# Optimization experiments

Measured on AMD Instinct MI355X. Metric: run time of the kernel, lower is better.

Reference implementation:

```python
import math
import jax
import jax.numpy as jnp
from jax import lax

D_MODEL = 1024
BATCH = 16
SEQ = 2048
DEPTH = 4
DEC_BATCH = 128
DEC_SEQ = 8
PAST_LEN = 8192
PAGE_SIZE = 128

N_MIXERS = 3
N_RWKV = (DEPTH + 2) // 3
N_MLA = (DEPTH + 1) // 3
N_MAMBA = DEPTH // 3

RW_HEAD = 64
RW_HEADS = D_MODEL // RW_HEAD
RW_DECAY_LORA = 64
RW_AAA_LORA = 64
RW_MV_LORA = 32
RW_GATE_LORA = 160
RW_LNX_EPS = 64e-5

MLA_HEADS = 16
MLA_Q_LORA = 512
MLA_KV_LORA = 256
MLA_NOPE = 64
MLA_ROPE = 32
MLA_V = 64
MLA_SCALE = 1.0 / math.sqrt(MLA_NOPE + MLA_ROPE)
ROPE_THETA = 10000.0
Q_BLOCK = 128

MB_INNER = 2 * D_MODEL
MB_HEAD = 64
MB_HEADS = MB_INNER // MB_HEAD
MB_GROUPS = 4
MB_STATE = 128
MB_CONV = 4
MB_CONV_DIM = MB_INNER + 2 * MB_GROUPS * MB_STATE
MB_IN_DIM = MB_INNER + MB_CONV_DIM + MB_HEADS
MB_CHUNK = 128

FFN_HIDDEN = 4 * D_MODEL
NORM_EPS = 1e-6
F32 = jnp.float32


def rmsnorm(x, g):
    xf = x.astype(F32)
    y = xf * lax.rsqrt(jnp.mean(xf * xf, axis=-1, keepdims=True) + NORM_EPS)
    return (y * g.astype(F32)).astype(x.dtype)


def rope(x, pos):
    half = MLA_ROPE // 2
    inv = ROPE_THETA ** (-jnp.arange(half, dtype=F32) / half)
    ang = pos.astype(F32)[:, None] * inv[None, :]
    shape = (pos.shape[0],) + (1,) * (x.ndim - 3) + (half,)
    cos = jnp.cos(ang).reshape(shape).astype(x.dtype)
    sin = jnp.sin(ang).reshape(shape).astype(x.dtype)
    x1, x2 = x[..., :half], x[..., half:]
    return jnp.concatenate([x1 * cos - x2 * sin, x2 * cos + x1 * sin], axis=-1)


def sqrelu_ffn(x, w1, w2):
    return jnp.square(jax.nn.relu(x @ w1)) @ w2


def _wkv_step(S, inp):
    r_t, w_t, k_t, v_t, a_t, b_t = inp
    sa = jnp.einsum('bhij,bhj->bhi', S, a_t)
    S = S * w_t[:, :, None, :] + sa[..., None] * b_t[:, :, None, :] + v_t[..., None] * k_t[:, :, None, :]
    return S, jnp.einsum('bhij,bhj->bhi', S, r_t)


def rwkv_mix(x, shift, wkv, v_first, vres, mu, w_rkv, w0, w1, w2, a0, a1, a2,
             g1, g2, k_k, k_a, r_k, lnx_w, lnx_b, w_o):
    b, t, c = x.shape
    hd = (b, t, RW_HEADS, RW_HEAD)
    x_prev = jnp.concatenate([shift[:, None].astype(x.dtype), x[:, :-1]], axis=1)
    xm = x[None] + (x_prev - x)[None] * mu[:, None, None, :]
    rkv = jnp.einsum('pbtc,pcd->pbtd', xm[:3], w_rkv)
    r, k, v = rkv[0], rkv[1], rkv[2]
    w_log = -jax.nn.softplus(-(w0 + jnp.tanh(xm[3] @ w1) @ w2)) - 0.5
    decay = jnp.exp(-jnp.exp(w_log.astype(F32)))
    if vres is None:
        v_first = v
    else:
        v0, v1, v2 = vres
        v = v + (v_first - v) * jax.nn.sigmoid(v0 + (xm[2] @ v1) @ v2)
    a = jax.nn.sigmoid(a0 + (xm[4] @ a1) @ a2)
    g = jax.nn.sigmoid(xm[5] @ g1) @ g2
    kk = (k * k_k).reshape(hd).astype(F32)
    kk = kk / jnp.maximum(jnp.linalg.norm(kk, axis=-1, keepdims=True), 1e-12)
    k = k * (1.0 + (a - 1.0) * k_a)
    rh, kh, vh, ah = [z.reshape(hd).astype(F32) for z in (r, k, v, a)]
    seq = tuple(jnp.moveaxis(z, 1, 0) for z in (rh, decay.reshape(hd), kh, vh, -kk, kk * ah))
    S, y = lax.scan(_wkv_step, wkv.astype(F32), seq)
    y = jnp.moveaxis(y, 0, 1)
    mean = jnp.mean(y, axis=-1, keepdims=True)
    var = jnp.mean(jnp.square(y - mean), axis=-1, keepdims=True)
    y = (y - mean) * lax.rsqrt(var + RW_LNX_EPS) * lnx_w.reshape(RW_HEADS, RW_HEAD) \
        + lnx_b.reshape(RW_HEADS, RW_HEAD)
    y = y + jnp.sum(rh * kh * r_k, axis=-1, keepdims=True) * vh
    out = (y.reshape(b, t, c).astype(x.dtype) * g) @ w_o
    return out, S, x[:, -1], v_first


def mla_project(x, pos, w_in, q_norm, kv_norm, w_uq, qn_norm, qr_norm, kr_norm):
    h = x @ w_in
    q_a = h[..., :MLA_Q_LORA]
    c_raw = h[..., MLA_Q_LORA:MLA_Q_LORA + MLA_KV_LORA]
    kp_raw = h[..., MLA_Q_LORA + MLA_KV_LORA:]
    q = jnp.einsum('btl,lhd->bthd', rmsnorm(q_a, q_norm), w_uq)
    q_nope = rmsnorm(q[..., :MLA_NOPE], qn_norm)
    q_pe = rope(rmsnorm(q[..., MLA_NOPE:], qr_norm), pos)
    c = rmsnorm(c_raw, kv_norm)
    k_pe = rope(rmsnorm(kp_raw, kr_norm), pos)
    return q_nope, q_pe, c, k_pe


def mla_keys(c, w_uk, kn_norm):
    return rmsnorm(jnp.einsum('...r,rhd->...hd', c, w_uk), kn_norm)


def mla_attend(q_nope, q_pe, k_nope, k_pe, c, mask, w_uv):
    s = jnp.einsum('bqhd,bkhd->bhqk', q_nope, k_nope) + jnp.einsum('bqhd,bkd->bhqk', q_pe, k_pe)
    s = jnp.where(mask, s.astype(F32) * MLA_SCALE, -jnp.inf)
    p = jax.nn.softmax(s, axis=-1).astype(c.dtype)
    o_lat = jnp.einsum('bhqk,bkr->bqhr', p, c)
    return jnp.einsum('bqhr,rhd->bqhd', o_lat, w_uv)


def mla_prompt(x, w_in, q_norm, kv_norm, w_uq, w_uk, w_uv, qn_norm, qr_norm, kn_norm, kr_norm, w_o):
    b, t, _ = x.shape
    pos = jnp.arange(t)
    qn, qp, c, kp = mla_project(x, pos, w_in, q_norm, kv_norm, w_uq, qn_norm, qr_norm, kr_norm)
    kn = mla_keys(c, w_uk, kn_norm)
    nb = t // Q_BLOCK
    qn_b = jnp.swapaxes(qn.reshape(b, nb, Q_BLOCK, MLA_HEADS, MLA_NOPE), 0, 1)
    qp_b = jnp.swapaxes(qp.reshape(b, nb, Q_BLOCK, MLA_HEADS, MLA_ROPE), 0, 1)
    kpos = jnp.arange(t)

    def block(args):
        qn_i, qp_i, i = args
        qpos = i * Q_BLOCK + jnp.arange(Q_BLOCK)
        return mla_attend(qn_i, qp_i, kn, kp, c, kpos[None, :] <= qpos[:, None], w_uv)

    o = lax.map(block, (qn_b, qp_b, jnp.arange(nb)))
    o = jnp.swapaxes(o, 0, 1).reshape(b, t, MLA_HEADS * MLA_V)
    return o @ w_o, c, kp


def mla_sample(x, pool_c, pool_kp, page_table, w_in, q_norm, kv_norm, w_uq, w_uk, w_uv,
               qn_norm, qr_norm, kn_norm, kr_norm, w_o):
    b, t, _ = x.shape
    pos = PAST_LEN + jnp.arange(t)
    qn, qp, c, kp = mla_project(x, pos, w_in, q_norm, kv_norm, w_uq, qn_norm, qr_norm, kr_norm)
    n_past = page_table.shape[1] * PAGE_SIZE
    mask = jnp.concatenate([jnp.ones((t, n_past), bool), jnp.tril(jnp.ones((t, t), bool))], axis=1)

    def one_seq(args):
        pt, qn_s, qp_s, c_s, kp_s = args
        c_all = jnp.concatenate([pool_c[pt].reshape(n_past, MLA_KV_LORA), c_s.astype(pool_c.dtype)], axis=0)
        kp_all = jnp.concatenate([pool_kp[pt].reshape(n_past, MLA_ROPE), kp_s.astype(pool_kp.dtype)], axis=0)
        kn_all = mla_keys(c_all, w_uk, kn_norm)
        return mla_attend(qn_s[None], qp_s[None], kn_all[None], kp_all[None], c_all[None], mask, w_uv)[0]

    o = lax.map(one_seq, (page_table, qn, qp, c, kp))
    return o.reshape(b, t, MLA_HEADS * MLA_V) @ w_o, c, kp


def ssd_scan(xh, dt, A, Bm, Cm, h0, chunk):
    b, t = xh.shape[0], xh.shape[1]
    nc = t // chunk
    r = MB_HEADS // MB_GROUPS

    def to_chunks(z):
        return jnp.moveaxis(z.reshape((b, nc, chunk) + z.shape[2:]), 1, 0)

    xc = to_chunks(xh.astype(F32).reshape(b, t, MB_GROUPS, r, MB_HEAD))
    dtc = to_chunks(dt.astype(F32).reshape(b, t, MB_GROUPS, r))
    Bc = to_chunks(Bm.astype(F32))
    Cc = to_chunks(Cm.astype(F32))
    a_gr = A.reshape(MB_GROUPS, r)
    causal = jnp.tril(jnp.ones((chunk, chunk), bool))[None, :, :, None, None]

    def step(h, inp):
        x_q, dt_q, b_q, c_q = inp
        acum = jnp.cumsum(dt_q * a_gr, axis=1)
        seg = acum[:, :, None] - acum[:, None, :]
        lmat = jnp.exp(jnp.where(causal, seg, -jnp.inf))
        xdt = x_q * dt_q[..., None]
        cb = jnp.einsum('bign,bjgn->bijg', c_q, b_q)
        y = jnp.einsum('bijgr,bjgrp->bigrp', cb[..., None] * lmat, xdt)
        y = y + jnp.einsum('bign,bgrpn->bigrp', c_q, h) * jnp.exp(acum)[..., None]
        to_end = jnp.exp(acum[:, -1:] - acum)
        h = h * jnp.exp(acum[:, -1])[..., None, None] \
            + jnp.einsum('bjgn,bjgrp->bgrpn', b_q, xdt * to_end[..., None])
        return h, y

    h, ys = lax.scan(step, h0.astype(F32).reshape(b, MB_GROUPS, r, MB_HEAD, MB_STATE), (xc, dtc, Bc, Cc))
    y = jnp.moveaxis(ys, 0, 1).reshape(b, t, MB_HEADS, MB_HEAD)
    return y, h.reshape(b, MB_HEADS, MB_HEAD, MB_STATE)


def mamba_mix(x, conv_state, ssm_state, w_in, conv_w, conv_b, dt_bias, a_log, d_skip, norm_w, w_o):
    b, t, _ = x.shape
    zxbcdt = x @ w_in
    z = zxbcdt[..., :MB_INNER]
    xbc = zxbcdt[..., MB_INNER:MB_INNER + MB_CONV_DIM]
    dt_raw = zxbcdt[..., MB_INNER + MB_CONV_DIM:]
    xpad = jnp.concatenate([conv_state.astype(xbc.dtype), xbc], axis=1)
    conv = conv_b + sum(xpad[:, j:j + t] * conv_w[j] for j in range(MB_CONV))
    xbc = jax.nn.silu(conv)
    new_conv = xpad[:, t:]
    gn = MB_GROUPS * MB_STATE
    xs = xbc[..., :MB_INNER].reshape(b, t, MB_HEADS, MB_HEAD)
    Bm = xbc[..., MB_INNER:MB_INNER + gn].reshape(b, t, MB_GROUPS, MB_STATE)
    Cm = xbc[..., MB_INNER + gn:].reshape(b, t, MB_GROUPS, MB_STATE)
# ... rest of the reference not shown
```

## Files before the change

kernel.hip:

```cpp
#include <hip/hip_runtime.h>
#include <cstdio>
#include <math.h>
#include <stdint.h>
#include <stddef.h>
#ifdef CPU_EMU
#define DEV inline
#else
#define DEV __device__ __forceinline__
#endif

namespace cfg {
#ifdef CFG_SMALL
constexpr int D = 128, BATCH = 2, SEQ = 32, DEPTH = 4, DB = 3, DS = 8, PAST = 64, PAGE = 16;
constexpr int RW_DL = 16, RW_AL = 16, RW_VL = 8, RW_GL = 24;
constexpr int MH = 2, QL = 64, KVL = 32;
constexpr int MB_GROUPS = 2;
#else
constexpr int D = 1024, BATCH = 16, SEQ = 2048, DEPTH = 4, DB = 128, DS = 8, PAST = 8192, PAGE = 128;
constexpr int RW_DL = 64, RW_AL = 64, RW_VL = 32, RW_GL = 160;
constexpr int MH = 16, QL = 512, KVL = 256;
constexpr int MB_GROUPS = 4;
#endif
constexpr int N_RWKV = (DEPTH + 2) / 3, N_MLA = (DEPTH + 1) / 3, N_MAMBA = DEPTH / 3;
constexpr int RH = 64, RHEADS = D / RH;
// ... 1581 lines not shown
            const size_t m0 = (size_t)b * SEQ + 128 * ck;
            int tl = tid; asm volatile("" : "+v"(tl));
            pg8::u32x4 xr[2];
#pragma unroll
            for (int q = 0; q < 2; ++q) { const int ci = tl + 512 * q; xr[q] = nx[q];
                *(LDSP pg8::u32x2*)(lds + SS_XIM + (ci >> 3) * SS_XR + (ci & 7) * 16) = (pg8::u32x2){xr[q].x, xr[q].y}; *(LDSP pg8::u32x2*)(lds + SS_XIM + (ci >> 3) * SS_XR + (ci & 7) * 16 + 8) = (pg8::u32x2){xr[q].z, xr[q].w}; }
#pragma unroll
            for (int q = 0; q < 4; ++q) { const int ci = tl + 512 * q;
                *(LDSP pg8::u32x4*)(lds + SS_BIM + (ci >> 4) * SS_BR + (ci & 15) * 16) = nB[q];
                *(LDSP pg8::u32x4*)(lds + SS_CIM + (ci >> 4) * SS_BR + (ci & 15) * 16) = nC[q]; }
            if (tl < 128) { tab[128 + tl] = ndt; tab[384 + tl] = ndt * Ah; }
            if (ck + 1 < SEQ / 128) SS_LOAD(ck + 1);
            __syncthreads();
            if (w == 0) {
                const float v0 = tab[384 + 2 * lane], v1 = tab[384 + 2 * lane + 1]; float s = v0 + v1;
#pragma unroll
                for (int o = 1; o < 64; o <<= 1) { const float u = __shfl_up(s, o); if (lane >= o) s += u; }
                tab[2 * lane] = s - v1; tab[2 * lane + 1] = s;
            }
            __syncthreads();
            const float alast = tab[127];
#pragma unroll
            for (int q = 0; q < 2; ++q) { const int ci = tl + 512 * q, row = ci >> 3; const float sc = __expf(alast - tab[row]) * tab[128 + row]; const unsigned xw[4] = {xr[q].x, xr[q].y, xr[q].z, xr[q].w}; unsigned ow[4];
#pragma unroll
                for (int e = 0; e < 4; ++e) ow[e] = pk2bf(__uint_as_float(xw[e] << 16) * sc, __uint_as_float(xw[e] & 0xffff0000u) * sc);
                *(LDSP pg8::u32x2*)(lds + SS_XSM + row * SS_XR + (ci & 7) * 16) = (pg8::u32x2){ow[0], ow[1]}; *(LDSP pg8::u32x2*)(lds + SS_XSM + row * SS_XR + (ci & 7) * 16 + 8) = (pg8::u32x2){ow[2], ow[3]}; }
            { int ln = lane; asm volatile("" : "+v"(ln)); const int a31 = ln & 31, a5 = ln >> 5;
              for (int tt = w; tt < 10; tt += 8) {
                int ib = tt < 1 ? 0 : (tt < 3 ? 1 : (tt < 6 ? 2 : 3)); const int jb = tt - (ib * (ib + 1)) / 2;
                f32x16_t ST;
#pragma unroll
                for (int r = 0; r < 16; ++r) ST[r] = 0.f;
#pragma unroll
                for (int s = 0; s < 8; ++s) { const bf16x8v a = *(const LDSP bf16x8v*)(lds + SS_BIM + (32 * jb + a31) * SS_BR + (16 * s + 8 * a5) * 2), bb = *(const LDSP bf16x8v*)(lds + SS_CIM + (32 * ib + a31) * SS_BR + (16 * s + 8 * a5) * 2);
                    ST = MFMA32(a, bb, ST); }
                const float ai = tab[32 * ib + a31];
#pragma unroll
                for (int g4 = 0; g4 < 4; ++g4) { const int jr = 32 * jb + 8 * g4 + 4 * a5; const pg8::f32x4 aj = *(const LDSP pg8::f32x4*)(tab + jr), dj = *(const LDSP pg8::f32x4*)(tab + 128 + jr);
#pragma unroll
                    for (int e = 0; e < 4; ++e) { const int jj = jr + e, ii = 32 * ib + a31; const float mv = jj <= ii ? ST[4 * g4 + e] * __expf(ai - aj[e]) * dj[e] : 0.f;
                        *(LDSP bf16_t*)(lds + SS_MTM + jj * SS_BR + ii * 2) = (bf16_t)(pk2bf(mv, 0.f) & 0xffffu); } }
              }
              const int nb = w >> 1, pb = w & 1;
#pragma unroll
              for (int r = 0; r < 16; ++r) *(LDSP bf16_t*)(lds + SS_HBM + (32 * nb + (r & 3) + 8 * (r >> 2) + 4 * a5) * SS_XR + (32 * pb + a31) * 2) = (bf16_t)(pk2bf(H[r], 0.f) & 0xffffu);
            }
            __syncthreads();
            { int ln = lane; asm volatile("" : "+v"(ln)); const int a31 = ln & 31, a5 = ln >> 5;
              const int pb = w & 1, ib = w >> 1, nb = w >> 1;
              f32x16_t Y;
#pragma unroll
              for (int r = 0; r < 16; ++r) Y[r] = 0.f;
#pragma unroll
              for (int s = 0; s < 8; ++s) { const bf16x8v a = ss_trfrag(lds + SS_HBM, SS_XR, 16 * s, 32 * pb, ln), bb = *(const LDSP bf16x8v*)(lds + SS_CIM + (32 * ib + a31) * SS_BR + (16 * s + 8 * a5) * 2);
                  Y = MFMA32(a, bb, Y); if (s & 1) __builtin_amdgcn_sched_barrier(0); }
              const float ei = __expf(tab[32 * ib + a31]);
#pragma unroll
              for (int r = 0; r < 16; ++r) Y[r] *= ei;
              for (int s = 0; s < 2 * (ib + 1); ++s) { const bf16x8v a = ss_trfrag(lds + SS_XIM, SS_XR, 16 * s, 32 * pb, ln), bb = ss_trfrag(lds + SS_MTM, SS_BR, 16 * s, 32 * ib, ln);
                  Y = MFMA32(a, bb, Y); }
              { const size_t mrow = m0 + 32 * ib + a31; float* yrow = fb.y + mrow * MB_INNER + hd * MB_HEAD + 32 * pb + 4 * a5;
#pragma unroll
                for (int g4 = 0; g4 < 4; ++g4) { const pg8::u32x2 xv = *(const LDSP pg8::u32x2*)(lds + SS_XIM + (32 * ib + a31) * SS_XR + (32 * pb + 8 * g4 + 4 * a5) * 2);
                    pg8::f32x4 o; o[0] = Y[4 * g4] + Dh * __uint_as_float(xv.x << 16); o[1] = Y[4 * g4 + 1] + Dh * __uint_as_float(xv.x & 0xffff0000u); o[2] = Y[4 * g4 + 2] + Dh * __uint_as_float(xv.y << 16); o[3] = Y[4 * g4 + 3] + Dh * __uint_as_float(xv.y & 0xffff0000u);
                    *(pg8::f32x4*)(yrow + 8 * g4) = o; } }
              const float dec = __expf(tab[127]);
#pragma unroll
              for (int r = 0; r < 16; ++r) H[r] *= dec;
#pragma unroll
              for (int s = 0; s < 8; ++s) { const bf16x8v a = ss_trfrag(lds + SS_BIM, SS_BR, 16 * s, 32 * nb, ln), bb = ss_trfrag(lds + SS_XSM, SS_XR, 16 * s, 32 * pb, ln);
                  H = MFMA32(a, bb, H); if (s & 1) __builtin_amdgcn_sched_barrier(0); }
            }
            __syncthreads();
        }
#undef SS_LOAD
        { const int nb = w >> 1, pb = w & 1; float* so = c.out + O_SSMP + (((size_t)j * BATCH + b) * MB_HEADS + hd) * MB_HEAD * MB_STATE;
#pragma unroll
          for (int r = 0; r < 16; ++r) so[(size_t)(32 * pb + l31) * MB_STATE + 32 * nb + (r & 3) + 8 * (r >> 2) + 4 * h5] = H[r]; }
    }
}
__device__ __forceinline__ void mb_scan_sample(const Ctx& c, const FastMb& fb, int l) {
    using namespace cfg; const int j = l / 3;
    const int tid = (int)tid_now(), p = tid >> 3, ns = tid & 7;
    for (int chain = blockIdx.x; chain < DB * MB_HEADS; chain += gridDim.x) {
        const int s = chain / MB_HEADS, hd = chain % MB_HEADS, g = hd / (MB_HEADS / MB_GROUPS);
        const float Ah = -expf(c.in[I_ALOG][j * MB_HEADS + hd]), Dh = c.in[I_BD][j * MB_HEADS + hd];
        const size_t so = ((((size_t)j * DB + s) * MB_HEADS + hd) * MB_HEAD + p) * MB_STATE + 16 * ns;
        float hs[16];
#pragma unroll
        for (int q = 0; q < 4; ++q) { const pg8::f32x4 v = *(const pg8::f32x4*)(c.in[I_SSM] + so + 4 * q); hs[4 * q] = v[0]; hs[4 * q + 1] = v[1]; hs[4 * q + 2] = v[2]; hs[4 * q + 3] = v[3]; }
        for (int t = 0; t < DS; ++t) {
            const size_t m = (size_t)MP + s * DS + t;
            const float dtv = fb.dt[m * MB_HEADS + hd], dA = expf(dtv * Ah), xv = bf2f(fb.xbcb[m * MB_CD + hd * MB_HEAD + p]), xdt = xv * dtv;
            const bf16_t* Bp = fb.xbcb + m * MB_CD + MB_INNER + g * MB_STATE + 16 * ns; const bf16_t* Cp = Bp + MB_GN;
            float yy = 0.f;
#pragma unroll
            for (int k = 0; k < 16; ++k) { hs[k] = hs[k] * dA + xdt * bf2f(Bp[k]); yy += bf2f(Cp[k]) * hs[k]; }
            yy += __shfl_xor(yy, 1); yy += __shfl_xor(yy, 2); yy += __shfl_xor(yy, 4);
            if (ns == 0) fb.y[m * MB_INNER + hd * MB_HEAD + p] = yy + Dh * xv;
        }
        float* oo = c.out + O_SSMS + so;
#pragma unroll
        for (int q = 0; q < 4; ++q) *(pg8::f32x4*)(oo + 4 * q) = (pg8::f32x4){hs[4 * q], hs[4 * q + 1], hs[4 * q + 2], hs[4 * q + 3]};
    }
}
constexpr int RC_RS = 144;
constexpr int RC_AT = 0, RC_RT = 4608, RC_BB = 9216, RC_KB = 13824, RC_BH = 18432, RC_KH = 23040, RC_VV = 27648, RC_UT = 32256, RC_GG = 36864;
constexpr int RC_SB = 41472;
constexpr int RC_NAK = 50688, RC_MRB = 53248, RC_MRK = 55808, RC_NS = 80;
constexpr int RC_NAB = 58368;
constexpr int RC_E = 62464;
constexpr int RC_YB = 70656;
constexpr int RC_GL = 78848, RC_BON = 79104, RC_VV2 = 79360, RC_GG2 = RC_VV2 + 4608, RC_END = RC_GG2 + 4608;
__device__ __forceinline__ bf16x8v rc_nat(const LDSP unsigned char* img, int stride, int row, int kofs) { return *(const LDSP bf16x8v*)(img + row * stride + kofs * 2); }
__device__ __forceinline__ int rc_row(int r, int h5) { return (r & 3) + 8 * (r >> 2) + 4 * h5; }
__device__ __forceinline__ void rc_st16(LDSP unsigned char* p, float v) { *(LDSP bf16_t*)p = (bf16_t)(pk2bf(v, 0.f) & 0xffffu); }


template <int S>
struct RcSub {
    static __device__ __forceinline__ void run(float (&acc)[32], const LDSP float* NAB, LDSP unsigned char* lds, int lane) {
        const float us = acc[S]; rc_st16(lds + RC_UT + S * RC_RS + lane * 2, us);
#pragma unroll
        for (int g4 = 0; g4 < 8; ++g4) { if (4 * g4 + 3 > S) { const pg8::f32x4 nv = *(const LDSP pg8::f32x4*)(NAB + S * 32 + 4 * g4);
#pragma unroll
            for (int e = 0; e < 4; ++e) { if (4 * g4 + e > S) acc[4 * g4 + e] = fmaf(nv[e], us, acc[4 * g4 + e]); } } }
        RcSub<S + 1>::run(acc, NAB, lds, lane);
    }
};
template <> struct RcSub<32> { static __device__ __forceinline__ void run(float (&)[32], const LDSP float*, LDSP unsigned char*, int) {} };

template <int J>
__device__ __forceinline__ void rw_scan_chunked(const Ctx& c, const FastRw& fr, LDSP unsigned char* lds) {
    using namespace cfg; constexpr int j = J;
    const int tid = (int)tid_now(), w = __builtin_amdgcn_readfirstlane(tid >> 6), lane = tid & 63, l31 = lane & 31, h5 = lane >> 5;
    LDSP float* Ef = (LDSP float*)(lds + RC_E); LDSP float* YB = (LDSP float*)(lds + RC_YB); LDSP float* GL = (LDSP float*)(lds + RC_GL); LDSP float* BON = (LDSP float*)(lds + RC_BON);
    LDSP float* NAB = (LDSP float*)(lds + RC_NAB);
    for (int chain = blockIdx.x; chain < NSEQ * RHEADS; chain += gridDim.x) {
        const int sq = chain / RHEADS, h = chain % RHEADS, T = seq_len(sq), m0 = seq_row0(sq), ch = h * RH + lane;
        const float p_w0 = c.in[I_W0][j * D + ch], p_a0 = c.in[I_A0][j * D + ch], p_kk = c.in[I_KK][j * D + ch], p_ka = c.in[I_KA][j * D + ch], p_rk = c.in[I_RK][(size_t)j * D + ch],
                    p_lnw = c.in[I_LNW][j * D + ch], p_lnb = c.in[I_LNB][j * D + ch], p_v0 = j > 0 ? c.in[I_V0][(j - 1) * D + ch] : 0.f;
        const int ib = (w >> 1) & 1, jb = w & 1;
        f32x16_t ST;
#pragma unroll
        for (int r = 0; r < 16; ++r) ST[r] = 0.f;
        if (w < 4 && sq >= BATCH) { const float* s0 = c.in[I_WKV] + (((size_t)j * DB + (sq - BATCH)) * RHEADS + h) * RH * RH;
#pragma unroll
            for (int r = 0; r < 16; ++r) ST[r] = s0[(size_t)(32 * ib + rc_row(r, h5)) * RH + 32 * jb + l31]; }
        const int nch = (T + 31) / 32;
        RwIn in[4];
#define RC_LOADIN(n) do { _Pragma("unroll") for (int q = 0; q < 4; ++q) { const int t_ = (n) * 32 + 4 * w + q; if (t_ < T) { const size_t m_ = (size_t)(m0 + t_); \
                const bf16_t* rk_ = fr.rkv + m_ * 3072 + ch; const bf16_t* lu_ = fr.lu + m_ * 4096 + ch; \
                in[q].r = rk_[0]; in[q].k = rk_[1024]; in[q].v = rk_[2048]; in[q].wp = lu_[0]; in[q].ap = lu_[1024]; in[q].g = lu_[2048]; in[q].vp = lu_[3072]; \
                in[q].vf = j > 0 ? fr.vf[m_ * D + ch] : 0.f; } } } while (0)
        __syncthreads();
        RC_LOADIN(0);
        for (int n = 0; n < nch; ++n) {
            const int tn = T - n * 32 < 32 ? T - n * 32 : 32;
            const int vvo = (n & 1) ? RC_VV2 : RC_VV, ggo = (n & 1) ? RC_GG2 : RC_GG, bno = (n & 1) ? 32 : 0;
            float q_r[4], q_k[4], q_a[4], q_b[4], q_e[4];
#pragma unroll
            for (int q = 0; q < 4; ++q) {
                const int tl = 4 * w + q, tg = n * 32 + tl;
                float r_ = 0.f, k2_ = 0.f, v_ = 0.f, a_ = 0.f, b_ = 0.f, e_ = 0.f, g_ = 0.f, bon_ = 0.f;
                if (tg < T) {
                    r_ = bf2f(in[q].r); const float k0_ = bf2f(in[q].k); v_ = bf2f(in[q].v);
                    e_ = 0.6065306597126334f * fsigmoid(p_w0 + bf2f(in[q].wp));
                    if (j == 0) fr.vf[(size_t)(m0 + tg) * D + ch] = v_; else v_ = v_ + (in[q].vf - v_) * fsigmoid(p_v0 + bf2f(in[q].vp));
                    const float as_ = fsigmoid(p_a0 + bf2f(in[q].ap)); float kk_ = k0_ * p_kk;
                    k2_ = k0_ * (1.0f + (as_ - 1.0f) * p_ka);
                    float n_ = red16(kk_ * kk_), e1_ = red16(r_ * k2_ * p_rk);
                    n_ = (rdl(n_, 0) + rdl(n_, 16)) + (rdl(n_, 32) + rdl(n_, 48)); bon_ = (rdl(e1_, 0) + rdl(e1_, 16)) + (rdl(e1_, 32) + rdl(e1_, 48));
                    kk_ *= __builtin_amdgcn_rcpf(fmaxf(__builtin_amdgcn_sqrtf(n_), 1e-12f));
                    a_ = -kk_; b_ = kk_ * as_; g_ = bf2f(in[q].g);
                }
                q_r[q] = r_; q_k[q] = k2_; q_a[q] = a_; q_b[q] = b_; q_e[q] = e_;
                Ef[tl * 64 + lane] = e_;
                rc_st16(lds + vvo + tl * RC_RS + lane * 2, v_); rc_st16(lds + ggo + tl * RC_RS + lane * 2, g_);
                if (lane == 0) BON[bno + tl] = bon_;
            }
            if (n + 1 < nch) RC_LOADIN(n + 1);
            if (w < 4) {
#pragma unroll
                for (int r = 0; r < 16; ++r) rc_st16(lds + RC_SB + (32 * ib + rc_row(r, h5)) * RC_RS + (32 * jb + l31) * 2, ST[r]);
            }
            __syncthreads();
            { float run = 0.f, base = 0.f;
#pragma unroll
              for (int s = 0; s < 32; ++s) { const float ev = Ef[s * 64 + lane]; if (s == 4 * w) base = run; run += ev; }
              const float cumL = run; float cum = base;
#pragma unroll
              for (int q = 0; q < 4; ++q) { const int tl = 4 * w + q; const float cprev = cum; cum += q_e[q];
                  const float gam = __expf(-cum), gamp = __expf(-cprev), ginv = __expf(cum), glr = __expf(cum - cumL);
                  rc_st16(lds + RC_AT + tl * RC_RS + lane * 2, q_a[q] * gamp); rc_st16(lds + RC_RT + tl * RC_RS + lane * 2, q_r[q] * gam);
                  rc_st16(lds + RC_BB + tl * RC_RS + lane * 2, q_b[q] * ginv); rc_st16(lds + RC_KB + tl * RC_RS + lane * 2, q_k[q] * ginv);
                  rc_st16(lds + RC_BH + tl * RC_RS + lane * 2, q_b[q] * glr); rc_st16(lds + RC_KH + tl * RC_RS + lane * 2, q_k[q] * glr); }
              if (w == 0) GL[lane] = __expf(-cumL); }
            __syncthreads();
            f32x16_t R1;
#pragma unroll
            for (int r = 0; r < 16; ++r) R1[r] = 0.f;
            { int ln = lane; asm volatile("" : "+v"(ln)); const int a31 = ln & 31, a5 = ln >> 5;
              if (w < 4) {
                  const int aoff = (w == 0) ? RC_BB : ((w < 2) ? RC_AT : RC_RT), boff = (w == 0) ? RC_AT : ((w & 1) ? RC_KB : RC_BB);
#pragma unroll
                  for (int ks = 0; ks < 4; ++ks) R1 = MFMA32(rc_nat(lds + aoff, RC_RS, a31, 16 * ks + 8 * a5), rc_nat(lds + boff, RC_RS, a31, 16 * ks + 8 * a5), R1);
#pragma unroll
                  for (int r = 0; r < 16; ++r) { const int rr = rc_row(r, a5), cc = a31;
                      if (w == 0) NAB[rr * 32 + cc] = (rr < cc) ? R1[r] : 0.f;
                      else { const bool keep = (w < 2) ? (cc < rr) : (cc <= rr); rc_st16(lds + (w == 1 ? RC_NAK : (w == 2 ? RC_MRB : RC_MRK)) + rr * RC_NS + cc * 2, keep ? R1[r] : 0.f); } }
              } else {
                  const int aoff = (w < 6) ? RC_AT : RC_RT, ibk = w & 1;
#pragma unroll
                  for (int ks = 0; ks < 4; ++ks) R1 = MFMA32(rc_nat(lds + aoff, RC_RS, a31, 16 * ks + 8 * a5), rc_nat(lds + RC_SB, RC_RS, 32 * ibk + a31, 16 * ks + 8 * a5), R1);
              } }
            __syncthreads();
            if (w == 4 || w == 5) { int ln = lane; asm volatile("" : "+v"(ln)); const int a31 = ln & 31, a5 = ln >> 5, ibk = w & 1;
#pragma unroll
                for (int ks = 0; ks < 2; ++ks) R1 = MFMA32(rc_nat(lds + RC_NAK, RC_NS, a31, 16 * ks + 8 * a5), ss_trfrag(lds + vvo, RC_RS, 16 * ks, 32 * ibk, ln), R1);
#pragma unroll
                for (int r = 0; r < 16; ++r) Ef[rc_row(r, a5) * 64 + 32 * ibk + a31] = R1[r]; }
            __syncthreads();
            if (w == 0) { float acc[32];
#pragma unroll
                for (int t = 0; t < 32; ++t) acc[t] = Ef[t * 64 + lane];
                RcSub<0>::run(acc, NAB, lds, lane); }
            __syncthreads();
            { int ln = lane; asm volatile("" : "+v"(ln)); const int a31 = ln & 31, a5 = ln >> 5;
              if (w >= 6) { const int ibk = w & 1;
#pragma unroll
                  for (int ks = 0; ks < 2; ++ks) { R1 = MFMA32(rc_nat(lds + RC_MRB, RC_NS, a31, 16 * ks + 8 * a5), ss_trfrag(lds + RC_UT, RC_RS, 16 * ks, 32 * ibk, ln), R1);
                                                   R1 = MFMA32(rc_nat(lds + RC_MRK, RC_NS, a31, 16 * ks + 8 * a5), ss_trfrag(lds + vvo, RC_RS, 16 * ks, 32 * ibk, ln), R1); }
#pragma unroll
                  for (int r = 0; r < 16; ++r) YB[rc_row(r, a5) * 64 + 32 * ibk + a31] = R1[r];
              } else if (w < 4) { const float gl = GL[32 * jb + a31];
#pragma unroll
                  for (int r = 0; r < 16; ++r) ST[r] *= gl;
#pragma unroll
                  for (int ks = 0; ks < 2; ++ks) { ST = MFMA32(ss_trfrag(lds + RC_UT, RC_RS, 16 * ks, 32 * ib, ln), ss_trfrag(lds + RC_BH, RC_RS, 16 * ks, 32 * jb, ln), ST);
                                                   ST = MFMA32(ss_trfrag(lds + vvo, RC_RS, 16 * ks, 32 * ib, ln), ss_trfrag(lds + RC_KH, RC_RS, 16 * ks, 32 * jb, ln), ST); } } }
            __syncthreads();
#pragma unroll
            for (int q = 0; q < 4; ++q) { const int tl = 4 * w + q; if (tl < tn) {
                const float y = YB[tl * 64 + lane], mean = wsum_dpp(y) * (1.0f / RH), d = y - mean, var = wsum_dpp(d * d) * (1.0f / RH);
                const float yn = d * __builtin_amdgcn_rsqf(var + LNX_EPS) * p_lnw + p_lnb;
                const float o = (yn + BON[bno + tl] * bf2f(*(const LDSP bf16_t*)(lds + vvo + tl * RC_RS + lane * 2))) * bf2f(*(const LDSP bf16_t*)(lds + ggo + tl * RC_RS + lane * 2));
                fr.yo[(size_t)(m0 + n * 32 + tl) * D + ch] = (bf16_t)(pk2bf(o, 0.f) & 0xffffu); } }
        }
#undef RC_LOADIN
        if (w < 4) { float* so = (sq < BATCH ? c.out + O_WKVP + (((size_t)j * BATCH + sq) * RHEADS + h) * RH * RH : c.out + O_WKVS + (((size_t)j * DB + (sq - BATCH)) * RHEADS + h) * RH * RH);
#pragma unroll
            for (int r = 0; r < 16; ++r) so[(size_t)(32 * ib + rc_row(r, h5)) * RH + 32 * jb + l31] = ST[r]; }
    }
}
template <int ACT, bool ACC>
__device__ __forceinline__ void gemm_dev(const float* __restrict__ A, int lda, const float* __restrict__ B, int ldb, float* C, int ldc, int M, int N, int K, unsigned short (*As)[40], unsigned short (*Bs)[40]) {
    const int tid = threadIdx.x, wave = tid >> 6, lane = tid & 63, wr = wave >> 1, wc = wave & 1, fr = lane & 15, fq = lane >> 4;
// ... 48 lines not shown
                }
    }
}

#define MRUN(ph, l) do { ph(c, l, gtid, gsz); xcd_barrier(bar); } while (0)
#define MGEMM(ACT, ACC, A, lda, B, ldb, C, ldc, M, N, K) do { gemm_dev<ACT, ACC>(A, lda, B, ldb, C, ldc, M, N, K, As, Bs); xcd_barrier(bar); } while (0)
#define KS_FFN 16
#define KS_1K 4
#define KS_MB 8
#ifndef ACC_KSPLIT
#define ACC_KSPLIT 1
#endif
#ifndef FFN_DOWN_KSPLIT
#define FFN_DOWN_KSPLIT 1
#endif
#define GBAR() xcd_barrier(bar)
#ifndef PROBE_DUP
#define PROBE_DUP 0
#endif
#define DUP(bit, ...) do { __VA_ARGS__; if (PROBE_DUP & (1 << (bit))) { GBAR(); __VA_ARGS__; } } while (0)
#define GTID_NOW() ((size_t)blockIdx.x * 512 + tid_now())
#define GSZ_NOW() ((size_t)gridDim.x * 512)
#define GW_NOW() ((int)(blockIdx.x * 8 + (tid_now() >> 6)))
#define NGW_NOW() ((int)(gridDim.x * 8))
#define LANE_NOW() ((int)(tid_now() & 63))
#undef MRUN
#undef MGEMM
#define MRUN(ph, l) do { ph(c, l, GTID_NOW(), GSZ_NOW()); xcd_barrier(bar); } while (0)
#define MGEMM(ACT, ACC, A, lda, B, ldb, C, ldc, M, N, K) do { gemm_dev<ACT, ACC>(A, lda, B, ldb, C, ldc, M, N, K, (unsigned short (*)[40])dynlds, (unsigned short (*)[40])(dynlds + 128 * 40 * 2)); xcd_barrier(bar); } while (0)
extern __shared__ __attribute__((aligned(16))) unsigned char dynlds[];

struct MegaArgs { Ctx c; Fast f; FastMla fm; FastRw fr; FastMb fb; unsigned* bar; };
constexpr int LDS_STAGE = 0, LDS_XB = 163840 - 64, LDS_BYTES = 163840;
static_assert(SD_END <= LDS_XB && SS_END <= LDS_XB && RC_END <= LDS_XB, "LDS map");

template <int L>
__device__ __forceinline__ void layer_mix_naive(const Ctx& c, const XcdBarrier& bar) {
    using namespace cfg;
    constexpr int l = L, kind = L % 3, j = L / 3;
    MRUN(ph_norm_mix, l);
    if constexpr (kind == 0) {
        MRUN(ph_rw_mix, l);
        const float* W = c.in[I_WRKV] + (size_t)j * 3 * D * D;
        MGEMM(0, false, c.xm[0], D, W, D, c.r, D, MTOT, D, D);
        MGEMM(0, false, c.xm[1], D, W + (size_t)D * D, D, c.k, D, MTOT, D, D);
        MGEMM(0, false, c.xm[2], D, W + (size_t)2 * D * D, D, c.v, D, MTOT, D, D);
        MGEMM(1, false, c.xm[3], D, c.in[I_W1] + (size_t)j * D * RW_DL, RW_DL, c.hw, RW_DL, MTOT, RW_DL, D);
        MGEMM(0, false, c.hw, RW_DL, c.in[I_W2] + (size_t)j * RW_DL * D, D, c.wpre, D, MTOT, D, RW_DL);
        MGEMM(0, false, c.xm[4], D, c.in[I_A1] + (size_t)j * D * RW_AL, RW_AL, c.ha, RW_AL, MTOT, RW_AL, D);
        MGEMM(0, false, c.ha, RW_AL, c.in[I_A2] + (size_t)j * RW_AL * D, D, c.apre, D, MTOT, D, RW_AL);
        if constexpr (j > 0) {
            MGEMM(0, false, c.xm[2], D, c.in[I_V1] + (size_t)(j - 1) * D * RW_VL, RW_VL, c.hv, RW_VL, MTOT, RW_VL, D);
            MGEMM(0, false, c.hv, RW_VL, c.in[I_V2] + (size_t)(j - 1) * RW_VL * D, D, c.vpre, D, MTOT, D, RW_VL);
        }
        MGEMM(2, false, c.xm[5], D, c.in[I_G1] + (size_t)j * D * RW_GL, RW_GL, c.hg, RW_GL, MTOT, RW_GL, D);
        MGEMM(0, false, c.hg, RW_GL, c.in[I_G2] + (size_t)j * RW_GL * D, D, c.g, D, MTOT, D, RW_GL);
        MRUN(ph_rw_prep, l); MRUN(ph_rw_scan, l); MRUN(ph_rw_post, l);
        MGEMM(0, true, c.yo, D, c.in[I_RWO] + (size_t)j * D * D, D, c.x, D, MTOT, D, D);
    } else if constexpr (kind == 1) {
        MGEMM(0, false, c.xn, D, c.in[I_MWIN] + (size_t)j * D * MLA_IN, MLA_IN, c.mh, MLA_IN, MTOT, MLA_IN, D);
        MRUN(ph_mla_norm1, l);
        MGEMM(0, false, c.qan, QL, c.in[I_WUQ] + (size_t)j * QL * MH * QD, MH * QD, c.q, MH * QD, MTOT, MH * QD, QL);
        MGEMM(0, false, c.c, KVL, c.in[I_WUK] + (size_t)j * KVL * MH * NOPE, MH * NOPE, c.knr, MH * NOPE, MTOT, MH * NOPE, KVL);
        MGEMM(0, false, c.c, KVL, c.in[I_WUV] + (size_t)j * KVL * MH * VD, MH * VD, c.vv, MH * VD, MTOT, MH * VD, KVL);
        MRUN(ph_mla_norm2, l); MRUN(ph_mla_attn_prompt, l); MRUN(ph_mla_score_sample, l); MRUN(ph_mla_softmax_sample, l); MRUN(ph_mla_pv_sample, l); MRUN(ph_mla_out_sample, l);
        MGEMM(0, true, c.ao, MH * VD, c.in[I_MWO] + (size_t)j * MH * VD * D, D, c.x, D, MTOT, D, MH * VD);
    } else {
        MGEMM(0, false, c.xn, D, c.in[I_BWIN] + (size_t)j * D * MB_IN, MB_IN, c.zx, MB_IN, MTOT, MB_IN, D);
        MRUN(ph_mb_conv, l); MRUN(ph_mb_dt, l); MRUN(ph_mb_scan, l); MRUN(ph_mb_gate, l);
        MGEMM(0, true, c.yzn, MB_INNER, c.in[I_BWO] + (size_t)j * MB_INNER * D, D, c.x, D, MTOT, D, MB_INNER);
    }
}


template <int L>
__device__ __forceinline__ void layer_rwkv_fast(const Ctx& c, const Fast& f, const FastRw& fr, const XcdBarrier& bar, LDSP unsigned char* lds) {
    using namespace cfg;
    constexpr int l = L, j = L / 3;
    if (L > 0) { fold_sample_rows(c.x, f.slab, KS_FFN, GW_NOW(), NGW_NOW(), LANE_NOW()); GBAR(); }
    DUP(9, rw_mix_fast(c, fr, l, GW_NOW(), NGW_NOW(), LANE_NOW()));
    GBAR();
    DUP(7, { pg8::Order<RwSel> S; S.init(MP / 256, MS / 256, 16, D, 1, gridDim.x, blockIdx.x);
      pg8::gemm_phase(lds, pg8::Gemm{fr.xm, fr.wrkvt + (size_t)j * 4096 * D, D, D, (size_t)MTOT * D}, S, EpiRwkv{fr.rkv, fr.hb}); });
    GBAR();
    DUP(26, { pg8::Order<> S; S.init(MP / 256, MS / 256, 16, 384, 1, gridDim.x, blockIdx.x);
      pg8::gemm_phase(lds, pg8::Gemm{fr.hb, fr.lorat + (size_t)j * 4096 * 384, 384, 384, 0}, S, pg8::EpiBf16<0>{fr.lu, 4096}); });
    GBAR();
    DUP(2, rw_scan_chunked<j>(c, fr, lds));
    GBAR();
    { pg8::Order<> S; S.init(MP / 256, MS / 256, 4, D, KS_1K, gridDim.x, blockIdx.x);
      pg8::gemm_phase(lds, pg8::Gemm{fr.yo, fr.wot + (size_t)j * D * D, D, D, 0}, S, pg8::EpiAccF32{c.x, D, f.slab, MP / 256, MS / 256, KS_1K}); }
    if (PROBE_DUP & (1 << 26)) { GBAR(); pg8::Order<> S; S.init(MP / 256, MS / 256, 4, D, KS_1K, gridDim.x, blockIdx.x);
      pg8::gemm_phase(lds, pg8::Gemm{fr.yo, fr.wot + (size_t)j * D * D, D, D, 0}, S, pg8::EpiAccF32{c.hmid, D, f.slab + (size_t)16 * 16 * 65536, MP / 256, MS / 256, KS_1K}); }
    GBAR();
}

__device__ __forceinline__ void layer_mamba_fast(const Ctx& c, const Fast& f, const FastMb& fb, const XcdBarrier& bar, LDSP unsigned char* lds) {
    using namespace cfg;
    constexpr int l = 2, j = 0;
    norm_rows_bf16(c.x, c.in[I_NMIX] + l * D, f.xnb, f.slab, KS_FFN, GW_NOW(), NGW_NOW(), LANE_NOW());
    GBAR();
    DUP(8, { pg8::Order<> S; S.init(MP / 256, MS / 256, 21, D, 1, gridDim.x, blockIdx.x);
      pg8::gemm_phase(lds, pg8::Gemm{f.xnb, fb.wbint, D, D, 0}, S, EpiMamba{fb.zb, fb.xbcr, fb.dtraw}); });
    GBAR();
    DUP(12, mb_conv_fast(c, fb, l, GTID_NOW(), GSZ_NOW(), false));
    GBAR();
    DUP(6, mb_ssd_prompt(c, fb, l, lds); mb_scan_sample(c, fb, l));
    GBAR();
    DUP(13, mb_gate_fast(c, fb, fb.y, l, GW_NOW(), NGW_NOW(), LANE_NOW()));
    GBAR();
    { pg8::Order<> S; S.init(MP / 256, MS / 256, 4, MB_INNER, KS_MB, gridDim.x, blockIdx.x);
      pg8::gemm_phase(lds, pg8::Gemm{fb.yzn, fb.wbot, MB_INNER, MB_INNER, 0}, S, pg8::EpiAccF32{c.x, D, f.slab, MP / 256, MS / 256, KS_MB}); }
    if (PROBE_DUP & (1 << 28)) { GBAR(); pg8::Order<> S; S.init(MP / 256, MS / 256, 4, MB_INNER, KS_MB, gridDim.x, blockIdx.x);
      pg8::gemm_phase(lds, pg8::Gemm{fb.yzn, fb.wbot, MB_INNER, MB_INNER, 0}, S, pg8::EpiAccF32{c.hmid, D, f.slab + (size_t)16 * 16 * 65536, MP / 256, MS / 256, KS_MB}); }
    GBAR();
}

__device__ __forceinline__ void layer_mla_fast(const Ctx& c, const Fast& f, const FastMla& fm, const XcdBarrier& bar, LDSP unsigned char* lds) {
    using namespace cfg;
    constexpr int l = 1, j = 0;
    norm_rows_bf16(c.x, c.in[I_NMIX] + l * D, f.xnb, f.slab, KS_FFN, GW_NOW(), NGW_NOW(), LANE_NOW());
    GBAR();
    DUP(27, { pg8::Order<> S; S.init(MP / 256, MS / 256, 4, D, 1, gridDim.x, blockIdx.x);
      pg8::gemm_phase(lds, pg8::Gemm{f.xnb, fm.wint, D, D, 0}, S, pg8::EpiF32{fm.mh, 1024, 1024}); });
    GBAR();
    DUP(14, mla_norm1_fast(c, fm, j, GW_NOW(), NGW_NOW(), LANE_NOW()));
    GBAR();
    DUP(27, { pg8::Order<> S; S.init(MP / 256, MS / 256, (MH * QD) / 256, QL, 1, gridDim.x, blockIdx.x);
      pg8::gemm_phase(lds, pg8::Gemm{fm.qan, fm.wuqt, QL, QL, 0}, S, pg8::EpiBf16<0>{fm.qraw, MH * QD}); }
    { pg8::Order<> S; S.init(MP / 256, MS / 256, 4, KVL, 1, gridDim.x, blockIdx.x);
      pg8::gemm_phase(lds, pg8::Gemm{fm.cb, fm.wukvt, KVL, KVL, 0}, S, pg8::EpiBf16<0>{fm.kvraw, 2048}); }
    { pg8::Order<> S; S.init(4, 0, MTOT / 256, KVL, 1, gridDim.x, blockIdx.x);
      pg8::gemm_phase(lds, pg8::Gemm{fm.wukvt + (size_t)1024 * KVL, fm.cb, KVL, KVL, 0}, S, pg8::EpiBf16<0>{fm.vT, MTOT}); });
    GBAR();
    DUP(15, mla_norm2_fast(c, fm, j, GW_NOW(), NGW_NOW(), LANE_NOW()));
    GBAR();
    DUP(5, attn_prompt_fast(fm.qf, fm.knb, fm.kpb, fm.vT, fm.aob, lds));
    __syncthreads();
    DUP(4, mla_sample_decode(c, fm, fm.qs, fm.opart, fm.lpart, j, lds));
    GBAR();
    DUP(16, mla_sample_combine(c, fm, fm.opart, fm.lpart, j, lds));
    GBAR();
    { pg8::Order<> S; S.init(MP / 256, MS / 256, 4, D, KS_1K, gridDim.x, blockIdx.x);
      pg8::gemm_phase(lds, pg8::Gemm{fm.aob, fm.wot, D, D, 0}, S, pg8::EpiAccF32{c.x, D, f.slab, MP / 256, MS / 256, KS_1K}); }
    if (PROBE_DUP & (1 << 27)) { GBAR(); pg8::Order<> S; S.init(MP / 256, MS / 256, 4, D, KS_1K, gridDim.x, blockIdx.x);
      pg8::gemm_phase(lds, pg8::Gemm{fm.aob, fm.wot, D, D, 0}, S, pg8::EpiAccF32{c.hmid, D, f.slab + (size_t)16 * 16 * 65536, MP / 256, MS / 256, KS_1K}); }
    GBAR();
}

template <int L>
__device__ __forceinline__ void layer_ffn_fast(const Ctx& c, const Fast& f, const XcdBarrier& bar, LDSP unsigned char* lds) {
    using namespace cfg;
    norm_rows_bf16(c.x, c.in[I_NFFN] + L * D, f.xnb, f.slab, (L % 3 == 2) ? KS_MB : KS_1K, GW_NOW(), NGW_NOW(), LANE_NOW());
    GBAR();
    DUP(0, { pg8::Order<> S; S.init(MP / 256, MS / 256, FFN / 256, D, 1, gridDim.x, blockIdx.x);
      pg8::gemm_phase(lds, pg8::Gemm{f.xnb, f.w1t + (size_t)L * FFN * D, D, D, 0}, S, pg8::EpiBf16<3>{f.hmidb, FFN}); });
    GBAR();
    { pg8::Order<> S; S.init(MP / 256, MS / 256, D / 256, FFN, (L == DEPTH - 1) ? 1 : KS_FFN, gridDim.x, blockIdx.x);
      pg8::gemm_phase(lds, pg8::Gemm{f.hmidb, f.w2t + (size_t)L * D * FFN, FFN, FFN, 0}, S, pg8::EpiAccF32{c.x, D, f.slab, MP / 256, MS / 256, (L == DEPTH - 1) ? 1 : KS_FFN}); }
    if (PROBE_DUP & (1 << 25)) { GBAR(); pg8::Order<> S; S.init(MP / 256, MS / 256, D / 256, FFN, (L == DEPTH - 1) ? 1 : KS_FFN, gridDim.x, blockIdx.x);
      pg8::gemm_phase(lds, pg8::Gemm{f.hmidb, f.w2t + (size_t)L * D * FFN, FFN, FFN, 0}, S, pg8::EpiAccF32{c.hmid, D, f.slab + (size_t)16 * 16 * 65536, MP / 256, MS / 256, (L == DEPTH - 1) ? 1 : KS_FFN}); }
    GBAR();
}

__global__ void __launch_bounds__(512, 2) mega10(MegaArgs a) {
    LDSP unsigned char* lds = (LDSP unsigned char*)dynlds;
    if (threadIdx.x < 4) ((LDSP unsigned*)(lds + LDS_XB))[threadIdx.x] = 0u;
    __syncthreads();
    XcdBarrier bar = xcd_barrier_post(a.bar, (volatile LAS unsigned*)(lds + LDS_XB));
// ... 71 lines not shown
```

Baseline: 9.028 ms.

## Fuse RWKV LoRA up-projection GEMM into chunked scan and prefetch Mamba sample inputs

Removes the separate LoRA up-projection GEMM phase and its grid barrier in the RWKV layer. Each scan block now loads the per-head LoRA weight slices into LDS and computes the w/a/g/v LoRA outputs per 32-token chunk with MFMA, reading them from LDS instead of from the global lu buffer. This drops the lu round trip through global memory and one global sync, at the cost of more LDS use, extra per-chunk syncs and MFMA work inside the serial scan. Separately, the Mamba sample scan prefetches the next chain's state and batches all dt/x/B/C loads ahead of the time loop, with packed bf16 unpacking and __expf.

```diff
diff --git a/kernel.hip b/kernel.hip
--- a/kernel.hip
+++ b/kernel.hip
@@ -1687,20 +1687,35 @@
 __device__ __forceinline__ void mb_scan_sample(const Ctx& c, const FastMb& fb, int l) {
     using namespace cfg; const int j = l / 3;
     const int tid = (int)tid_now(), p = tid >> 3, ns = tid & 7;
+    pg8::f32x4 hn[4];
+    { const int chain = blockIdx.x; if (chain < DB * MB_HEADS) { const size_t so = ((((size_t)j * DB + chain / MB_HEADS) * MB_HEADS + chain % MB_HEADS) * MB_HEAD + p) * MB_STATE + 16 * ns;
+#pragma unroll
+        for (int q = 0; q < 4; ++q) hn[q] = *(const pg8::f32x4*)(c.in[I_SSM] + so + 4 * q); } }
     for (int chain = blockIdx.x; chain < DB * MB_HEADS; chain += gridDim.x) {
         const int s = chain / MB_HEADS, hd = chain % MB_HEADS, g = hd / (MB_HEADS / MB_GROUPS);
         const float Ah = -expf(c.in[I_ALOG][j * MB_HEADS + hd]), Dh = c.in[I_BD][j * MB_HEADS + hd];
         const size_t so = ((((size_t)j * DB + s) * MB_HEADS + hd) * MB_HEAD + p) * MB_STATE + 16 * ns;
         float hs[16];
 #pragma unroll
-        for (int q = 0; q < 4; ++q) { const pg8::f32x4 v = *(const pg8::f32x4*)(c.in[I_SSM] + so + 4 * q); hs[4 * q] = v[0]; hs[4 * q + 1] = v[1]; hs[4 * q + 2] = v[2]; hs[4 * q + 3] = v[3]; }
+        for (int q = 0; q < 4; ++q) { hs[4 * q] = hn[q][0]; hs[4 * q + 1] = hn[q][1]; hs[4 * q + 2] = hn[q][2]; hs[4 * q + 3] = hn[q][3]; }
+        { const int cn = chain + gridDim.x; if (cn < DB * MB_HEADS) { const size_t sn = ((((size_t)j * DB + cn / MB_HEADS) * MB_HEADS + cn % MB_HEADS) * MB_HEAD + p) * MB_STATE + 16 * ns;
+#pragma unroll
+            for (int q = 0; q < 4; ++q) hn[q] = *(const pg8::f32x4*)(c.in[I_SSM] + sn + 4 * q); } }
+        float dtv[DS]; unsigned short xr[DS]; pg8::u32x4 Bq[DS][2], Cq[DS][2];
+#pragma unroll
+        for (int t = 0; t < DS; ++t) { const size_t m = (size_t)MP + s * DS + t; dtv[t] = fb.dt[m * MB_HEADS + hd]; xr[t] = fb.xbcb[m * MB_CD + hd * MB_HEAD + p];
+            const bf16_t* Bp = fb.xbcb + m * MB_CD + MB_INNER + g * MB_STATE + 16 * ns; Bq[t][0] = *(const pg8::u32x4*)Bp; Bq[t][1] = *(const pg8::u32x4*)(Bp + 8);
+            Cq[t][0] = *(const pg8::u32x4*)(Bp + MB_GN); Cq[t][1] = *(const pg8::u32x4*)(Bp + MB_GN + 8); }
+#pragma unroll
         for (int t = 0; t < DS; ++t) {
             const size_t m = (size_t)MP + s * DS + t;
-            const float dtv = fb.dt[m * MB_HEADS + hd], dA = expf(dtv * Ah), xv = bf2f(fb.xbcb[m * MB_CD + hd * MB_HEAD + p]), xdt = xv * dtv;
-            const bf16_t* Bp = fb.xbcb + m * MB_CD + MB_INNER + g * MB_STATE + 16 * ns; const bf16_t* Cp = Bp + MB_GN;
+            const float dA = __expf(dtv[t] * Ah), xv = bf2f(xr[t]), xdt = xv * dtv[t];
+            const unsigned bw[8] = {Bq[t][0].x, Bq[t][0].y, Bq[t][0].z, Bq[t][0].w, Bq[t][1].x, Bq[t][1].y, Bq[t][1].z, Bq[t][1].w};
+            const unsigned cw[8] = {Cq[t][0].x, Cq[t][0].y, Cq[t][0].z, Cq[t][0].w, Cq[t][1].x, Cq[t][1].y, Cq[t][1].z, Cq[t][1].w};
             float yy = 0.f;
 #pragma unroll
-            for (int k = 0; k < 16; ++k) { hs[k] = hs[k] * dA + xdt * bf2f(Bp[k]); yy += bf2f(Cp[k]) * hs[k]; }
+            for (int k = 0; k < 8; ++k) { hs[2 * k] = hs[2 * k] * dA + xdt * __uint_as_float(bw[k] << 16); hs[2 * k + 1] = hs[2 * k + 1] * dA + xdt * __uint_as_float(bw[k] & 0xffff0000u);
+                yy += __uint_as_float(cw[k] << 16) * hs[2 * k] + __uint_as_float(cw[k] & 0xffff0000u) * hs[2 * k + 1]; }
             yy += __shfl_xor(yy, 1); yy += __shfl_xor(yy, 2); yy += __shfl_xor(yy, 4);
             if (ns == 0) fb.y[m * MB_INNER + hd * MB_HEAD + p] = yy + Dh * xv;
         }
@@ -1716,7 +1731,9 @@
 constexpr int RC_NAB = 58368;
 constexpr int RC_E = 62464;
 constexpr int RC_YB = 70656;
-constexpr int RC_GL = 78848, RC_BON = 79104, RC_VV2 = 79360, RC_GG2 = RC_VV2 + 4608, RC_END = RC_GG2 + 4608;
+constexpr int RC_GL = 78848, RC_BON = 79104, RC_VV2 = 79360, RC_GG2 = RC_VV2 + 4608, RC_END0 = RC_GG2 + 4608;
+constexpr int RC_WW = RC_END0, RC_WA = RC_WW + 64 * 144, RC_WG = RC_WA + 64 * 144, RC_WV = RC_WG + 64 * 336, RC_LUO = RC_WV + 64 * 80, RC_END = RC_LUO + 4 * 4608;
+constexpr int RC_HB = RC_AT, RC_HBS = 784;
 __device__ __forceinline__ bf16x8v rc_nat(const LDSP unsigned char* img, int stride, int row, int kofs) { return *(const LDSP bf16x8v*)(img + row * stride + kofs * 2); }
 __device__ __forceinline__ int rc_row(int r, int h5) { return (r & 3) + 8 * (r >> 2) + 4 * h5; }
 __device__ __forceinline__ void rc_st16(LDSP unsigned char* p, float v) { *(LDSP bf16_t*)p = (bf16_t)(pk2bf(v, 0.f) & 0xffffu); }
@@ -1741,6 +1758,7 @@
     const int tid = (int)tid_now(), w = __builtin_amdgcn_readfirstlane(tid >> 6), lane = tid & 63, l31 = lane & 31, h5 = lane >> 5;
     LDSP float* Ef = (LDSP float*)(lds + RC_E); LDSP float* YB = (LDSP float*)(lds + RC_YB); LDSP float* GL = (LDSP float*)(lds + RC_GL); LDSP float* BON = (LDSP float*)(lds + RC_BON);
     LDSP float* NAB = (LDSP float*)(lds + RC_NAB);
+    int hcur = -1;
     for (int chain = blockIdx.x; chain < NSEQ * RHEADS; chain += gridDim.x) {
         const int sq = chain / RHEADS, h = chain % RHEADS, T = seq_len(sq), m0 = seq_row0(sq), ch = h * RH + lane;
         const float p_w0 = c.in[I_W0][j * D + ch], p_a0 = c.in[I_A0][j * D + ch], p_kk = c.in[I_KK][j * D + ch], p_ka = c.in[I_KA][j * D + ch], p_rk = c.in[I_RK][(size_t)j * D + ch],
@@ -1753,16 +1771,42 @@
 #pragma unroll
             for (int r = 0; r < 16; ++r) ST[r] = s0[(size_t)(32 * ib + rc_row(r, h5)) * RH + 32 * jb + l31]; }
         const int nch = (T + 31) / 32;
-        RwIn in[4];
+        if (h != hcur) {
+            __syncthreads();
+            const bf16_t* lw = fr.lorat + (size_t)j * 4096 * 384;
+            for (int ci = tid; ci < 64 * 8; ci += 512) { const int row = ci >> 3, c8 = ci & 7;
+                *(LDSP pg8::u32x4*)(lds + RC_WW + row * 144 + c8 * 16) = *(const pg8::u32x4*)(lw + (size_t)(0 * 1024 + h * 64 + row) * 384 + 0 + c8 * 8);
+                *(LDSP pg8::u32x4*)(lds + RC_WA + row * 144 + c8 * 16) = *(const pg8::u32x4*)(lw + (size_t)(1 * 1024 + h * 64 + row) * 384 + 64 + c8 * 8); }
+            for (int ci = tid; ci < 64 * 20; ci += 512) { const int row = ci / 20, c20 = ci % 20;
+                *(LDSP pg8::u32x4*)(lds + RC_WG + row * 336 + c20 * 16) = *(const pg8::u32x4*)(lw + (size_t)(2 * 1024 + h * 64 + row) * 384 + 128 + c20 * 8); }
+            for (int ci = tid; ci < 64 * 4; ci += 512) { const int row = ci >> 2, c4 = ci & 3;
+                *(LDSP pg8::u32x4*)(lds + RC_WV + row * 80 + c4 * 16) = *(const pg8::u32x4*)(lw + (size_t)(3 * 1024 + h * 64 + row) * 384 + 288 + c4 * 8); }
+            hcur = h;
+        }
+        RwIn in[4]; pg8::u32x4 hbr[3];
 #define RC_LOADIN(n) do { _Pragma("unroll") for (int q = 0; q < 4; ++q) { const int t_ = (n) * 32 + 4 * w + q; if (t_ < T) { const size_t m_ = (size_t)(m0 + t_); \
-                const bf16_t* rk_ = fr.rkv + m_ * 3072 + ch; const bf16_t* lu_ = fr.lu + m_ * 4096 + ch; \
-                in[q].r = rk_[0]; in[q].k = rk_[1024]; in[q].v = rk_[2048]; in[q].wp = lu_[0]; in[q].ap = lu_[1024]; in[q].g = lu_[2048]; in[q].vp = lu_[3072]; \
-                in[q].vf = j > 0 ? fr.vf[m_ * D + ch] : 0.f; } } } while (0)
+                const bf16_t* rk_ = fr.rkv + m_ * 3072 + ch; in[q].r = rk_[0]; in[q].k = rk_[1024]; in[q].v = rk_[2048]; \
+                in[q].vf = j > 0 ? fr.vf[m_ * D + ch] : 0.f; } } \
+            _Pragma("unroll") for (int k3 = 0; k3 < 3; ++k3) { const int ci_ = tid + 512 * k3, tk_ = ci_ / 48, t_ = (n) * 32 + tk_; \
+                hbr[k3] = t_ < T ? *(const pg8::u32x4*)(fr.hb + (size_t)(m0 + t_) * 384 + (ci_ % 48) * 8) : (pg8::u32x4){0u, 0u, 0u, 0u}; } } while (0)
         __syncthreads();
         RC_LOADIN(0);
         for (int n = 0; n < nch; ++n) {
             const int tn = T - n * 32 < 32 ? T - n * 32 : 32;
             const int vvo = (n & 1) ? RC_VV2 : RC_VV, ggo = (n & 1) ? RC_GG2 : RC_GG, bno = (n & 1) ? 32 : 0;
+#pragma unroll
+            for (int k3 = 0; k3 < 3; ++k3) { const int ci_ = tid + 512 * k3; *(LDSP pg8::u32x4*)(lds + RC_HB + (ci_ / 48) * RC_HBS + (ci_ % 48) * 16) = hbr[k3]; }
+            __syncthreads();
+            { int ln = lane; asm volatile("" : "+v"(ln)); const int a31 = ln & 31, a5 = ln >> 5; const int grp = w >> 1, nb = w & 1;
+              const int koff = grp == 0 ? 0 : (grp == 1 ? 64 : (grp == 2 ? 128 : 288)), nks = grp == 2 ? 10 : (grp == 3 ? 2 : 4);
+              const int wof = grp == 0 ? RC_WW : (grp == 1 ? RC_WA : (grp == 2 ? RC_WG : RC_WV)), wst = grp == 2 ? 336 : (grp == 3 ? 80 : 144);
+              f32x16_t LA;
+#pragma unroll
+              for (int r = 0; r < 16; ++r) LA[r] = 0.f;
+              for (int ks = 0; ks < nks; ++ks) LA = MFMA32(rc_nat(lds + RC_HB, RC_HBS, a31, koff + 16 * ks + 8 * a5), rc_nat(lds + wof, wst, 32 * nb + a31, 16 * ks + 8 * a5), LA);
+#pragma unroll
+              for (int r = 0; r < 16; ++r) rc_st16(lds + RC_LUO + grp * 4608 + rc_row(r, a5) * RC_RS + (32 * nb + a31) * 2, LA[r]); }
+            __syncthreads();
             float q_r[4], q_k[4], q_a[4], q_b[4], q_e[4];
 #pragma unroll
             for (int q = 0; q < 4; ++q) {
@@ -1770,14 +1814,14 @@
                 float r_ = 0.f, k2_ = 0.f, v_ = 0.f, a_ = 0.f, b_ = 0.f, e_ = 0.f, g_ = 0.f, bon_ = 0.f;
                 if (tg < T) {
                     r_ = bf2f(in[q].r); const float k0_ = bf2f(in[q].k); v_ = bf2f(in[q].v);
-                    e_ = 0.6065306597126334f * fsigmoid(p_w0 + bf2f(in[q].wp));
-                    if (j == 0) fr.vf[(size_t)(m0 + tg) * D + ch] = v_; else v_ = v_ + (in[q].vf - v_) * fsigmoid(p_v0 + bf2f(in[q].vp));
-                    const float as_ = fsigmoid(p_a0 + bf2f(in[q].ap)); float kk_ = k0_ * p_kk;
+                    e_ = 0.6065306597126334f * fsigmoid(p_w0 + bf2f(*(const LDSP bf16_t*)(lds + RC_LUO + 0 * 4608 + tl * RC_RS + lane * 2)));
+                    if (j == 0) fr.vf[(size_t)(m0 + tg) * D + ch] = v_; else v_ = v_ + (in[q].vf - v_) * fsigmoid(p_v0 + bf2f(*(const LDSP bf16_t*)(lds + RC_LUO + 3 * 4608 + tl * RC_RS + lane * 2)));
+                    const float as_ = fsigmoid(p_a0 + bf2f(*(const LDSP bf16_t*)(lds + RC_LUO + 1 * 4608 + tl * RC_RS + lane * 2))); float kk_ = k0_ * p_kk;
                     k2_ = k0_ * (1.0f + (as_ - 1.0f) * p_ka);
                     float n_ = red16(kk_ * kk_), e1_ = red16(r_ * k2_ * p_rk);
                     n_ = (rdl(n_, 0) + rdl(n_, 16)) + (rdl(n_, 32) + rdl(n_, 48)); bon_ = (rdl(e1_, 0) + rdl(e1_, 16)) + (rdl(e1_, 32) + rdl(e1_, 48));
                     kk_ *= __builtin_amdgcn_rcpf(fmaxf(__builtin_amdgcn_sqrtf(n_), 1e-12f));
-                    a_ = -kk_; b_ = kk_ * as_; g_ = bf2f(in[q].g);
+                    a_ = -kk_; b_ = kk_ * as_; g_ = bf2f(*(const LDSP bf16_t*)(lds + RC_LUO + 2 * 4608 + tl * RC_RS + lane * 2));
                 }
                 q_r[q] = r_; q_k[q] = k2_; q_a[q] = a_; q_b[q] = b_; q_e[q] = e_;
                 Ef[tl * 64 + lane] = e_;
@@ -1992,9 +2036,6 @@
     GBAR();
     DUP(7, { pg8::Order<RwSel> S; S.init(MP / 256, MS / 256, 16, D, 1, gridDim.x, blockIdx.x);
       pg8::gemm_phase(lds, pg8::Gemm{fr.xm, fr.wrkvt + (size_t)j * 4096 * D, D, D, (size_t)MTOT * D}, S, EpiRwkv{fr.rkv, fr.hb}); });
-    GBAR();
-    DUP(26, { pg8::Order<> S; S.init(MP / 256, MS / 256, 16, 384, 1, gridDim.x, blockIdx.x);
-      pg8::gemm_phase(lds, pg8::Gemm{fr.hb, fr.lorat + (size_t)j * 4096 * 384, 384, 384, 0}, S, pg8::EpiBf16<0>{fr.lu, 4096}); });
     GBAR();
     DUP(2, rw_scan_chunked<j>(c, fr, lds));
     GBAR();
```

After: 8.822 ms. -2.3%, faster.
